# Performance work log

Measured on AMD Instinct MI355X. Metric: run time of the kernel, lower is better.

The kernel has to match this reference:

```python
"""Hybrid decoder layer with parallel head groups (Hymba-style integration).

One pre-RMSNorm sub-layer per layer. A single combined input projection of the
normalised stream is partitioned column-wise into two head groups:
  * mLSTM matrix-memory group (xLSTM): q, k, v, exponential input gate,
    sigmoid forget gate, sigmoid output gate, SiLU gate path; chunkwise-parallel
    stabilised matrix-memory recurrence; per-head RMSNorm.
  * Mamba-2 SSD group: z gate, x/B/C (depthwise causal conv + SiLU), dt; grouped
    B/C heads; chunked state-space-duality scan; gated RMSNorm.
Both group outputs are concatenated over head groups and mapped back by one
output projection; plain residual add; one final RMSNorm.

Inputs:  x (BATCH, SEQ, D_MODEL) float32 plus per-layer parameters stacked on a
leading DEPTH axis. Output: (BATCH, SEQ, D_MODEL).
"""
import jax, jax.numpy as jnp
from jax import lax
import numpy as np

D_MODEL = 1024
BATCH = 4
SEQ = 8192
DEPTH = 1

D_INNER = 2 * D_MODEL
M_WIDTH = D_INNER // 2
M_HEADS = 4
M_DV = M_WIDTH // M_HEADS
M_DQK = M_DV // 2
M_QK = M_HEADS * M_DQK
M_CHUNK = 128
GATE_CAP = 15.0
S_WIDTH = D_INNER - M_WIDTH
S_HEADDIM = 64
S_HEADS = S_WIDTH // S_HEADDIM
S_GROUPS = 2
S_STATE = 128
S_CONV = 4
S_CHUNK = 128
S_CONV_CH = S_WIDTH + 2 * S_GROUPS * S_STATE
EPS = 1e-6

IN_SIZES = (M_QK, M_QK, M_WIDTH, M_HEADS, M_HEADS, M_WIDTH, M_WIDTH, S_WIDTH, S_CONV_CH, S_HEADS)
D_IN_PROJ = sum(IN_SIZES)
SPLIT_POINTS = tuple(int(p) for p in np.cumsum(IN_SIZES)[:-1])


def rms_norm(x, w):
    xf = x.astype(jnp.float32)
    y = xf * lax.rsqrt(jnp.mean(xf * xf, axis=-1, keepdims=True) + EPS)
    return (y * w.astype(jnp.float32)).astype(x.dtype)


def soft_cap(u):
    return GATE_CAP * jnp.tanh(u / GATE_CAP)


def mlstm_chunkwise(q, k, v, log_i, log_f):
    """Stabilised mLSTM, chunkwise-parallel.
    q, k: (B,T,H,DQK); v: (B,T,H,DV); log_i, log_f: (B,T,H) float32.
    Returns h_tilde = (C_t q_t) / max(|n_t . q_t|, exp(-m_t)) as (B,T,H,DV) float32."""
    f32 = jnp.float32
    Bsz, T = q.shape[0], q.shape[1]
    L = M_CHUNK
    NC = T // L
    q = q.astype(f32).reshape(Bsz, NC, L, M_HEADS, M_DQK) * (M_DQK ** -0.5)
    k = k.astype(f32).reshape(Bsz, NC, L, M_HEADS, M_DQK)
    v = v.astype(f32).reshape(Bsz, NC, L, M_HEADS, M_DV)
    li = log_i.reshape(Bsz, NC, L, M_HEADS).transpose(0, 3, 1, 2)
    lf = log_f.reshape(Bsz, NC, L, M_HEADS).transpose(0, 3, 1, 2)
    b = jnp.cumsum(lf, axis=-1)
    b_last = b[..., -1]
    g = b_last[..., None] - b + li
    g_max = jnp.max(g, axis=-1)
    w = jnp.exp(g - g_max[..., None])
    C_loc = jnp.einsum('bhcs,bcshk,bcshv->cbhkv', w, k, v)
    n_loc = jnp.einsum('bhcs,bcshk->cbhk', w, k)

    def step(carry, inp):
        C, n, m = carry
        a, gm, Cl, nl = inp
        m_new = jnp.maximum(a + m, gm)
        s_old = jnp.exp(a + m - m_new)
        s_loc = jnp.exp(gm - m_new)
        C_new = s_old[..., None, None] * C + s_loc[..., None, None] * Cl
        n_new = s_old[..., None] * n + s_loc[..., None] * nl
        return (C_new, n_new, m_new), (C, n, m)

    init = (jnp.zeros((Bsz, M_HEADS, M_DQK, M_DV), f32),
            jnp.zeros((Bsz, M_HEADS, M_DQK), f32),
            jnp.zeros((Bsz, M_HEADS), f32))
    xs = (jnp.moveaxis(b_last, 2, 0), jnp.moveaxis(g_max, 2, 0), C_loc, n_loc)
    _, (C_prev, n_prev, m_prev) = lax.scan(step, init, xs)
    m_prev = jnp.moveaxis(m_prev, 0, 2)

    causal = jnp.tril(jnp.ones((L, L), dtype=bool))
    D = b[..., :, None] - b[..., None, :] + li[..., None, :]
    D = jnp.where(causal, D, -jnp.inf)
    m_inter = b + m_prev[..., None]
    m_j = jnp.maximum(m_inter, jnp.max(D, axis=-1))
    S = jnp.einsum('bcjhk,bcshk->bhcjs', q, k) * jnp.exp(D - m_j[..., None])
    num = jnp.einsum('bhcjs,bcshv->bcjhv', S, v)
    den = jnp.sum(S, axis=-1)
    inter_scale = jnp.exp(m_inter - m_j)
    num = num + jnp.einsum('bcjhk,cbhkv->bcjhv', q, C_prev) * inter_scale.transpose(0, 2, 3, 1)[..., None]
    den = den + jnp.einsum('bcjhk,cbhk->bhcj', q, n_prev) * inter_scale
    denom = jnp.maximum(jnp.abs(den), jnp.exp(-m_j))
    h = num / denom.transpose(0, 2, 3, 1)[..., None]
    return h.reshape(Bsz, T, M_HEADS, M_DV)


def causal_depthwise_conv(u, w, b):
    kern = jnp.transpose(w)[:, None, :].astype(u.dtype)
    out = lax.conv_general_dilated(u, kern, window_strides=(1,), padding=[(S_CONV - 1, 0)],
                                   dimension_numbers=('NWC', 'WIO', 'NWC'),
                                   feature_group_count=u.shape[-1])
    return out + b.astype(u.dtype)


def ssd_chunked(x, dt, A, Bm, Cm):
    """Mamba-2 SSD scan. x (B,T,H,P); dt (B,T,H) f32; A (H,) negative f32;
    Bm, Cm (B,T,G,N). Returns y (B,T,H,P) float32 (without D skip)."""
    f32 = jnp.float32
    Bsz, T = x.shape[0], x.shape[1]
    L = S_CHUNK
    NC = T // L
    R = S_HEADS // S_GROUPS
    x = x.astype(f32).reshape(Bsz, NC, L, S_GROUPS, R, S_HEADDIM)
    dt = dt.reshape(Bsz, NC, L, S_GROUPS, R)
    Bm = Bm.astype(f32).reshape(Bsz, NC, L, S_GROUPS, S_STATE)
    Cm = Cm.astype(f32).reshape(Bsz, NC, L, S_GROUPS, S_STATE)
    a = (dt * A.reshape(S_GROUPS, R)).transpose(0, 3, 4, 1, 2)
    a_cum = jnp.cumsum(a, axis=-1)
    xdt = x * dt[..., None]
    causal = jnp.tril(jnp.ones((L, L), dtype=bool))
    decay = jnp.exp(jnp.where(causal, a_cum[..., :, None] - a_cum[..., None, :], -jnp.inf))
    CB = jnp.einsum('bclgn,bcsgn->bgcls', Cm, Bm)
    y_diag = jnp.einsum('bgcls,bgrcls,bcsgrp->bclgrp', CB, decay, xdt)
    decay_end = jnp.exp(a_cum[..., -1:] - a_cum)
    states = jnp.einsum('bcsgn,bgrcs,bcsgrp->cbgrpn', Bm, decay_end, xdt)
    chunk_decay = jnp.moveaxis(jnp.exp(a_cum[..., -1]), -1, 0)

    def step(h, inp):
        dA, s = inp
        return dA[..., None, None] * h + s, h

    h0 = jnp.zeros((Bsz, S_GROUPS, R, S_HEADDIM, S_STATE), f32)
    _, h_prev = lax.scan(step, h0, (chunk_decay, states))
    y_off = jnp.einsum('bclgn,cbgrpn,bgrcl->bclgrp', Cm, h_prev, jnp.exp(a_cum))
    return (y_diag + y_off).reshape(Bsz, T, S_HEADS, S_HEADDIM)


def setup_inputs(seed: int = 0) -> dict:
    key = jax.random.key(seed)
    ks = jax.random.split(key, 16)
    f32 = jnp.float32
    x = jax.random.normal(ks[0], (BATCH, SEQ, D_MODEL), f32)
    norm_w = 1.0 + 0.01 * jax.random.normal(ks[1], (DEPTH, D_MODEL), f32)
    w_in = jax.random.normal(ks[2], (DEPTH, D_MODEL, D_IN_PROJ), f32) * D_MODEL ** -0.5
    b_igate = 0.1 * jax.random.normal(ks[3], (DEPTH, M_HEADS), f32)
    b_fgate = jnp.linspace(3.0, 6.0, M_HEADS, dtype=f32)[None, :] + 0.1 * jax.random.normal(ks[4], (DEPTH, M_HEADS), f32)
    conv_w = jax.random.normal(ks[5], (DEPTH, S_CONV_CH, S_CONV), f32) * S_CONV ** -0.5
    conv_b = 0.01 * jax.random.normal(ks[6], (DEPTH, S_CONV_CH), f32)
    dt0 = jnp.exp(jax.random.uniform(ks[7], (DEPTH, S_HEADS), f32, minval=float(np.log(1e-3)), maxval=float(np.log(1e-1))))
    dt_bias = dt0 + jnp.log(-jnp.expm1(-dt0))
    a_log = jnp.log(jax.random.uniform(ks[8], (DEPTH, S_HEADS), f32, minval=1.0, maxval=16.0))
    d_skip = 1.0 + 0.1 * jax.random.normal(ks[9], (DEPTH, S_HEADS), f32)
    mlstm_norm_w = 1.0 + 0.01 * jax.random.normal(ks[10], (DEPTH, M_WIDTH), f32)
    ssd_norm_w = 1.0 + 0.01 * jax.random.normal(ks[11], (DEPTH, S_WIDTH), f32)
    w_out = jax.random.normal(ks[12], (DEPTH, D_INNER, D_MODEL), f32) * D_INNER ** -0.5
    final_norm_w = 1.0 + 0.01 * jax.random.normal(ks[13], (D_MODEL,), f32)
    return {"x": x, "norm_w": norm_w, "w_in": w_in, "b_igate": b_igate, "b_fgate": b_fgate,
            "conv_w": conv_w, "conv_b": conv_b, "dt_bias": dt_bias, "a_log": a_log,
            "d_skip": d_skip, "mlstm_norm_w": mlstm_norm_w, "ssd_norm_w": ssd_norm_w,
            "w_out": w_out, "final_norm_w": final_norm_w}


def reference(x, norm_w, w_in, b_igate, b_fgate, conv_w, conv_b, dt_bias, a_log, d_skip,
              mlstm_norm_w, ssd_norm_w, w_out, final_norm_w):
    f32 = jnp.float32
    dtype = x.dtype
    Bsz, T = x.shape[0], x.shape[1]
    for l in range(DEPTH):
        h = rms_norm(x, norm_w[l])
        proj = h @ w_in[l]
        q, k, v, i_pre, f_pre, o_pre, z_m, z_s, xbc, dt_raw = jnp.split(proj, SPLIT_POINTS, axis=-1)

        log_i = soft_cap(i_pre.astype(f32) + b_igate[l].astype(f32))
        log_f = jax.nn.log_sigmoid(soft_cap(f_pre.astype(f32) + b_fgate[l].astype(f32)))
        hm = mlstm_chunkwise(q.reshape(Bsz, T, M_HEADS, M_DQK),
                             k.reshape(Bsz, T, M_HEADS, M_DQK),
                             v.reshape(Bsz, T, M_HEADS, M_DV), log_i, log_f)
        hm = hm * lax.rsqrt(jnp.mean(hm * hm, axis=-1, keepdims=True) + EPS)
        hm = hm.reshape(Bsz, T, M_WIDTH) * mlstm_norm_w[l].astype(f32)
        hm = hm * jax.nn.sigmoid(o_pre.astype(f32)) * jax.nn.silu(z_m.astype(f32))

        xbc = jax.nn.silu(causal_depthwise_conv(xbc, conv_w[l], conv_b[l]))
        xs, Bm, Cm = jnp.split(xbc, (S_WIDTH, S_WIDTH + S_GROUPS * S_STATE), axis=-1)
        xs = xs.reshape(Bsz, T, S_HEADS, S_HEADDIM)
        dt = jax.nn.softplus(dt_raw.astype(f32) + dt_bias[l].astype(f32))
        A = -jnp.exp(a_log[l].astype(f32))
        y = ssd_chunked(xs, dt, A,
                        Bm.reshape(Bsz, T, S_GROUPS, S_STATE),
                        Cm.reshape(Bsz, T, S_GROUPS, S_STATE))
        y = y + d_skip[l].astype(f32)[:, None] * xs.astype(f32)
        y = y.reshape(Bsz, T, S_WIDTH) * jax.nn.silu(z_s.astype(f32))
        yg = y.reshape(Bsz, T, S_GROUPS, S_WIDTH // S_GROUPS)
        yg = yg * lax.rsqrt(jnp.mean(yg * yg, axis=-1, keepdims=True) + EPS)
        y = yg.reshape(Bsz, T, S_WIDTH) * ssd_norm_w[l].astype(f32)

        mix = jnp.concatenate([hm, y], axis=-1).astype(dtype)
        x = x + mix @ w_out[l]
    return rms_norm(x, final_norm_w)
```

## Files before the change

### kernel.hip

```cpp
#include <hip/hip_runtime.h>
#include <hip/hip_cooperative_groups.h>
#include <cstdio>
namespace cg = cooperative_groups;

#define LAS __attribute__((address_space(3)))
typedef unsigned short u16;
typedef short bf16x8 __attribute__((ext_vector_type(8)));
typedef float f32x4 __attribute__((ext_vector_type(4)));
typedef float f32x2 __attribute__((ext_vector_type(2)));
typedef unsigned u32x4 __attribute__((ext_vector_type(4)));
typedef unsigned u32x2 __attribute__((ext_vector_type(2)));
typedef __bf16 bf16x2_t __attribute__((ext_vector_type(2)));

#ifndef ONE_LAUNCH
#define ONE_LAUNCH 1
#endif

constexpr int T = 32768, DM = 1024, SEQ = 8192, NCH = 64, CL = 128;
constexpr int DIN = 6680;
constexpr int LDP = 6656;
constexpr int PQ = 0, PK = 512, PV = 1024, PZM = 2048, PO = 3072, PZS = 4096, PX = 5120, PBM = 6144, PCM = 6400;
constexpr int NGT = 32;
constexpr float EPS = 1e-6f, CAP = 15.0f;
constexpr int NTHR = 512;
constexpr int LDS_BYTES = 163840;

constexpr size_t WS_WTIN = 0;
constexpr size_t WS_WTOUT = WS_WTIN + (size_t)LDP * DM * 2;
constexpr size_t WS_G = WS_WTOUT + (size_t)1024 * 2048 * 2;
constexpr size_t WS_NLOC = WS_G + (size_t)T * NGT * 4;
constexpr size_t WS_MBL = WS_NLOC + (size_t)1024 * 128 * 4;
constexpr size_t WS_MGM = WS_MBL + 4096;
constexpr size_t WS_MPREV = WS_MGM + 4096;
constexpr size_t WS_SDEC = WS_MPREV + 4096;
constexpr size_t WS_BAR = WS_SDEC + 16384;
constexpr size_t WS_RSG = WS_BAR + 16384;
constexpr size_t WS_LU = WS_RSG + (size_t)T * 2 * 4;
constexpr size_t WS_LB = WS_LU + (size_t)1024 * 128 * 4;
constexpr size_t WS_SG = WS_LB + (size_t)1024 * 128 * 4;
constexpr size_t WS_H = WS_SG + (size_t)512 * 2048 * 4;
constexpr size_t WS_P = WS_H + (size_t)T * DM * 2;
constexpr size_t WS_END = WS_P + (size_t)T * LDP * 2;

struct Params {
    const float *x, *norm_w, *w_in, *b_i, *b_f, *conv_w, *conv_b, *dt_bias, *a_log, *d_skip, *mnw, *snw, *w_out, *fnw;
    float* out; unsigned char* ws; int ph_lo, ph_hi;
};

__device__ __forceinline__ unsigned pk2(float lo, float hi) { f32x2 v = {lo, hi}; bf16x2_t b = __builtin_convertvector(v, bf16x2_t); return __builtin_bit_cast(unsigned, b); }
__device__ __forceinline__ u16 f2bf(float f) { return (u16)(pk2(f, 0.f) & 0xffffu); }
__device__ __forceinline__ float bf2f(u16 b) { return __uint_as_float((unsigned)b << 16); }
__device__ __forceinline__ float bflo(unsigned u) { return __uint_as_float(u << 16); }
__device__ __forceinline__ float bfhi(unsigned u) { return __uint_as_float(u & 0xffff0000u); }
__device__ __forceinline__ void unpack8(const u32x4 v, float* f) {
    f[0] = bflo(v.x); f[1] = bfhi(v.x); f[2] = bflo(v.y); f[3] = bfhi(v.y); f[4] = bflo(v.z); f[5] = bfhi(v.z); f[6] = bflo(v.w); f[7] = bfhi(v.w);
}
__device__ __forceinline__ float wave_sum(float v) {
#pragma unroll
    for (int o = 1; o < 64; o <<= 1) v += __shfl_xor(v, o);
    return v;
}
__device__ __forceinline__ float siluf(float v) { return v * __builtin_amdgcn_rcpf(1.f + __expf(-v)); }
__device__ __forceinline__ float sigmf(float v) { return __builtin_amdgcn_rcpf(1.f + __expf(-v)); }
__device__ __forceinline__ float softplusf(float v) { return fmaxf(v, 0.f) + log1pf(expf(-fabsf(v))); }
__device__ __forceinline__ float softcap(float v) { return CAP * tanhf(v * (1.0f / CAP)); }
#define LDS_WAIT() asm volatile("s_waitcnt lgkmcnt(0)" ::: "memory")

template <int MT, int NT, int KS>
__device__ __forceinline__ void mma_lds(f32x4 (&acc)[MT][NT], const LAS u16* A, int lda, const LAS u16* B, int ldb, int lane) {
    const int r = lane & 15, q = lane >> 4;
#pragma unroll
    for (int ks = 0; ks < KS; ++ks) {
        asm volatile("" ::: "memory");
        bf16x8 a[MT], b[NT];
#pragma unroll
        for (int m = 0; m < MT; ++m) a[m] = *(const LAS bf16x8*)(A + (m * 16 + r) * lda + ks * 32 + q * 8);
#pragma unroll
        for (int n = 0; n < NT; ++n) b[n] = *(const LAS bf16x8*)(B + (n * 16 + r) * ldb + ks * 32 + q * 8);
#pragma unroll
        for (int m = 0; m < MT; ++m)
#pragma unroll
            for (int n = 0; n < NT; ++n) acc[m][n] = __builtin_amdgcn_mfma_f32_16x16x32_bf16(a[m], b[n], acc[m][n], 0, 0, 0);
    }
}


typedef short v4i16_t __attribute__((ext_vector_type(4)));
__device__ __forceinline__ bf16x8 frag_tr(const LAS u16* X, int ld, int k0, int n0, int lane) {
    const int g = lane >> 4, a = lane & 15;
    const LAS u16* p0 = X + (k0 + 8 * g + (a >> 2)) * ld + n0 + (a & 3) * 4;
    const v4i16_t lo = __builtin_amdgcn_ds_read_tr16_b64_v4i16((LAS v4i16_t*)p0);
    const v4i16_t hi = __builtin_amdgcn_ds_read_tr16_b64_v4i16((LAS v4i16_t*)(p0 + 4 * ld));
    return __builtin_shufflevector(lo, hi, 0, 1, 2, 3, 4, 5, 6, 7);
}
template <int MT, int NT, int KS>
__device__ __forceinline__ void mma_lds_bt(f32x4 (&acc)[MT][NT], const LAS u16* A, int lda, const LAS u16* B, int ldb, int lane) {
    const int r = lane & 15, q = lane >> 4;
#pragma unroll
    for (int ks = 0; ks < KS; ++ks) {
        asm volatile("" ::: "memory");
        bf16x8 a[MT], b[NT];
#pragma unroll
        for (int m = 0; m < MT; ++m) a[m] = *(const LAS bf16x8*)(A + (m * 16 + r) * lda + ks * 32 + q * 8);
#pragma unroll
        for (int n = 0; n < NT; ++n) b[n] = frag_tr(B, ldb, ks * 32, n * 16, lane);
#pragma unroll
        for (int m = 0; m < MT; ++m)
#pragma unroll
            for (int n = 0; n < NT; ++n) acc[m][n] = __builtin_amdgcn_mfma_f32_16x16x32_bf16(a[m], b[n], acc[m][n], 0, 0, 0);
    }
}
template <int MT, int NT, int KS>
__device__ __forceinline__ void mma_lds_tt(f32x4 (&acc)[MT][NT], const LAS u16* A, int lda, const LAS u16* B, int ldb, int lane) {
#pragma unroll
    for (int ks = 0; ks < KS; ++ks) {
        asm volatile("" ::: "memory");
        bf16x8 a[MT], b[NT];
#pragma unroll
        for (int m = 0; m < MT; ++m) a[m] = frag_tr(A, lda, ks * 32, m * 16, lane);
#pragma unroll
        for (int n = 0; n < NT; ++n) b[n] = frag_tr(B, ldb, ks * 32, n * 16, lane);
#pragma unroll
        for (int m = 0; m < MT; ++m)
#pragma unroll
            for (int n = 0; n < NT; ++n) acc[m][n] = __builtin_amdgcn_mfma_f32_16x16x32_bf16(a[m], b[n], acc[m][n], 0, 0, 0);
    }
}

namespace pg8 {
constexpr int BM = 256, BK = 64, HALF = 128, HTB = HALF * BK * 2, STAGE_BYTES = 8 * HTB, NXCD = 8, WGM = 8;
__device__ __forceinline__ int lds_byte(int r, int c) { const int st = (r >> 4) * 2 + (c >> 5), rr = r & 15, cc = c & 31, ob = rr * 64 + cc * 2; return st * 1024 + (ob ^ (((ob >> 9) & 1) << 5)); }
__device__ __forceinline__ void stage_rc(int b, int& R, int& C) { const int st = b / 1024, sb = b % 1024, swz = sb ^ (((sb >> 9) & 1) << 5); R = (st >> 1) * 16 + swz / 64; C = (st & 1) * 32 + (swz % 64) / 2; }
__device__ __forceinline__ int perm32(int rho) { const int n = rho >> 4, i = rho & 15; return 8 * (i >> 2) + 4 * n + (i & 3); }
struct Unit { int pm, pn; };
struct Gemm { const u16* A; const u16* Bt; int M, N, K, lda; };
struct StaticOrder {
    int nM, nN, nwg, G, c;
    __device__ void init(int M, int N, int G_, int c_) { nM = M / BM; nN = N / BM; nwg = nM * nN; G = G_; c = c_; }
    __device__ bool next(int i, Unit& u) const {
        const long Lx = (long)i * G + c; if (Lx >= nwg) return false;
        int wgid = (int)Lx; { const int q = nwg / NXCD, r = nwg % NXCD, xcd = wgid % NXCD, off = wgid / NXCD; wgid = (xcd < r ? xcd * (q + 1) : r * (q + 1) + (xcd - r) * q) + off; }
        const int nig = WGM * nN, gid = wgid / nig, fm = gid * WGM, gsz = (nM - fm) < WGM ? (nM - fm) : WGM;
        u.pm = fm + ((wgid % nig) % gsz); u.pn = (wgid % nig) / gsz; return true;
    }
};
struct EpiP {
    static constexpr bool PERM = true, HORNER = false;
    u16* O; int ldc; const float* rsg;
    __device__ __forceinline__ void operator()(const f32x4 (&acc)[2][2][4][2], const Unit& u, int wr, int wc, int fr, int fq) const {
        const int row0 = u.pm * BM + wr * 64 + fr; const int col0 = u.pn * BM + wc * 32 + 8 * fq;
        if (u.pn >= 8 && u.pn < 16) {
            const int gcol = 2048 + 128 * (u.pn - 8) + wc * 32 + 8 * fq;
#pragma unroll
            for (int ai = 0; ai < 2; ++ai)
#pragma unroll
                for (int m = 0; m < 4; ++m) { u16* rowp = O + (size_t)(row0 + ai * HALF + m * 16) * ldc + gcol;
                    float gt[8];
#pragma unroll
                    for (int n = 0; n < 2; ++n)
#pragma unroll
                        for (int i = 0; i < 4; ++i) { const float zo = acc[ai][1][m][n][i]; gt[n * 4 + i] = zo * __builtin_amdgcn_rcpf((1.f + __expf(-acc[ai][0][m][n][i])) * (1.f + __expf(-zo))); }
                    u32x4 w; w.x = pk2(gt[0], gt[1]); w.y = pk2(gt[2], gt[3]); w.z = pk2(gt[4], gt[5]); w.w = pk2(gt[6], gt[7]);
                    __builtin_nontemporal_store(w, (u32x4*)rowp); }
            return;
        }
        const bool zs_tile = u.pn >= 16 && u.pn < 20;
#pragma unroll
        for (int ai = 0; ai < 2; ++ai)
#pragma unroll
            for (int m = 0; m < 4; ++m) { u16* rowp = O + (size_t)(row0 + ai * HALF + m * 16) * ldc + col0;
#pragma unroll
                for (int bj = 0; bj < 2; ++bj) { f32x4 v0 = acc[ai][bj][m][0], v1 = acc[ai][bj][m][1];
                    if (zs_tile) {
#pragma unroll
                        for (int i = 0; i < 4; ++i) { v0[i] = siluf(v0[i]); v1[i] = siluf(v1[i]); } }
                    u32x4 w; w.x = pk2(v0[0], v0[1]); w.y = pk2(v0[2], v0[3]); w.z = pk2(v1[0], v1[1]); w.w = pk2(v1[2], v1[3]);
                    __builtin_nontemporal_store(w, (u32x4*)(rowp + bj * HALF)); } }
    }
};
struct EpiOut {
    static constexpr bool PERM = true, HORNER = true;
    u16* Z; const float* res; int ldc; const float* rsg;
    __device__ __forceinline__ void operator()(const f32x4 (&acc)[2][2][4][2], const Unit& u, int wr, int wc, int fr, int fq, const LAS unsigned char* fac) const {
        const int row0 = u.pm * BM + wr * 64 + fr, col0 = u.pn * BM + wc * 32 + 8 * fq;
#pragma unroll
        for (int ai = 0; ai < 2; ++ai)
#pragma unroll
            for (int m = 0; m < 4; ++m) { u16* rowp = Z + (size_t)(row0 + ai * HALF + m * 16) * ldc + col0;
                const float r1 = ((const LAS float*)fac)[2 * (ai * HALF + wr * 64 + m * 16 + fr) + 1];
#pragma unroll
                for (int bj = 0; bj < 2; ++bj) { const f32x4 v0 = acc[ai][bj][m][0] * r1, v1 = acc[ai][bj][m][1] * r1;
                    u32x4 w; w.x = pk2(v0[0], v0[1]); w.y = pk2(v0[2], v0[3]); w.z = pk2(v1[0], v1[1]); w.w = pk2(v1[2], v1[3]);
                    *(u32x4*)(rowp + bj * HALF) = w; } }
    }
};

template <class Epi, class Sched>
__device__ __forceinline__ void gemm_phase(LAS unsigned char* lds, const Gemm g, const Sched& S, const Epi& E) {
    const int tid = threadIdx.x, wid = __builtin_amdgcn_readfirstlane(tid >> 6), lane = tid & 63, wr = wid >> 2, wc = wid & 3, fr = lane & 15, fq = lane >> 4;
    const int K = g.K, nt = K / BK, lda = g.lda;
    unsigned voffA[2], voffB[2];
#pragma unroll
    for (int i = 0; i < 2; ++i) { int R, C; stage_rc(tid * 16 + i * 8192, R, C); const int Rb = Epi::PERM ? ((R & ~31) + perm32(R & 31)) : R;
        voffA[i] = (unsigned)(R * lda + C) * 2u; voffB[i] = (unsigned)(Rb * K + C) * 2u; }
    const size_t kstep = (size_t)(BK * 2);
    const size_t hstepA = (size_t)HALF * lda * 2, hstepB = (size_t)HALF * K * 2;
    const size_t tstepA = 2 * hstepA, tstepB = 2 * hstepB;
    const unsigned ldsw = (unsigned)wid * 1024u;
    const int aoff = lds_byte(wr * 64 + fr, fq * 8), boff = lds_byte(wc * 32 + fr, fq * 8);
#define PG8_SA(b, h) (((b) * 2 + (h)) * HTB)
#define PG8_SB(b, h) ((4 + (b) * 2 + (h)) * HTB)
#define PG8_STAGE(bufoff, gbase, voff) do { _Pragma("unroll") for (int _i = 0; _i < 2; ++_i) \
        __builtin_amdgcn_global_load_lds((const unsigned*)((const char*)(gbase) + (voff)[_i]), (LAS unsigned*)(lds + (bufoff) + ldsw + _i * 8192), 16, 0, 0); } while (0)
#define PG8_LDA(dst, b, h) do { _Pragma("unroll") for (int m = 0; m < 4; ++m) _Pragma("unroll") for (int k = 0; k < 2; ++k) dst[m][k] = *(const LAS bf16x8*)(lds + PG8_SA(b, h) + aoff + m * 2048 + k * 1024); } while (0)
#define PG8_LDB(dst, b, h) do { _Pragma("unroll") for (int n = 0; n < 2; ++n) _Pragma("unroll") for (int k = 0; k < 2; ++k) dst[n][k] = *(const LAS bf16x8*)(lds + PG8_SB(b, h) + boff + n * 2048 + k * 1024); } while (0)
#define PG8_MMA(ai, bj, At, Bt) do { __builtin_amdgcn_s_setprio(1); _Pragma("unroll") for (int m = 0; m < 4; ++m) _Pragma("unroll") for (int n = 0; n < 2; ++n) _Pragma("unroll") for (int k = 0; k < 2; ++k) \
        acc[ai][bj][m][n] = __builtin_amdgcn_mfma_f32_16x16x32_bf16(Bt[n][k], At[m][k], acc[ai][bj][m][n], 0, 0, 0); __builtin_amdgcn_s_setprio(0); } while (0)
#define PG8_WAIT_V(n) asm volatile("s_waitcnt vmcnt(" #n ")" ::: "memory")
#define PG8_WAIT_L(n) asm volatile("s_waitcnt lgkmcnt(" #n ")" ::: "memory")
#define PG8_BAR __builtin_amdgcn_s_barrier()
#define PG8_SCHED __builtin_amdgcn_sched_barrier(0)
    Unit cur, nxt; int ui = 0;
    if (!S.next(0, cur)) return;
    f32x4 acc[2][2][4][2];
#pragma unroll
    for (int a = 0; a < 2; ++a)
#pragma unroll
        for (int b = 0; b < 2; ++b)
#pragma unroll
            for (int m = 0; m < 4; ++m)
#pragma unroll
                for (int n = 0; n < 2; ++n) acc[a][b][m][n] = (f32x4){0.f, 0.f, 0.f, 0.f};
    bf16x8 At[4][2], B0[2][2], B1[2][2];
    const char* cA = (const char*)g.A + (size_t)cur.pm * tstepA; const char* cB = (const char*)g.Bt + (size_t)cur.pn * tstepB;
#define PG8_AK(t_) ((size_t)(t_) * kstep)
#define PG8_HLOAD(u_) do { if constexpr (Epi::HORNER) { __builtin_amdgcn_global_load_lds((const unsigned*)(E.rsg + 2 * (size_t)(u_).pm * BM + tid), (LAS unsigned*)(lds + STAGE_BYTES + (ui & 1) * 2048 + wid * 256), 4, 0, 0); } } while (0)
#define PG8_HSCALE(second_) do { _Pragma("unroll") for (int ai = 0; ai < 2; ++ai) _Pragma("unroll") for (int m = 0; m < 4; ++m) { asm volatile("" ::: "memory"); \
        const f32x2 rr_ = *(const LAS f32x2*)(lds + STAGE_BYTES + (ui & 1) * 2048 + 8 * (ai * HALF + wr * 64 + m * 16 + fr)); const float hf_ = (second_) ? rr_.x * __builtin_amdgcn_rcpf(rr_.y) : __builtin_amdgcn_rcpf(rr_.x); \
        _Pragma("unroll") for (int bj = 0; bj < 2; ++bj) _Pragma("unroll") for (int n = 0; n < 2; ++n) acc[ai][bj][m][n] *= hf_; } } while (0)
    PG8_HLOAD(cur);
    PG8_STAGE(PG8_SB(0, 0), cB, voffB); PG8_STAGE(PG8_SA(0, 0), cA + PG8_AK(0), voffA); PG8_STAGE(PG8_SB(0, 1), cB + hstepB, voffB); PG8_STAGE(PG8_SA(0, 1), cA + PG8_AK(0) + hstepA, voffA);
    if (wr == 1) PG8_BAR;
    PG8_WAIT_V(4); PG8_BAR;
    PG8_STAGE(PG8_SB(1, 0), cB + kstep, voffB); PG8_STAGE(PG8_SA(1, 0), cA + PG8_AK(1), voffA); PG8_STAGE(PG8_SB(1, 1), cB + hstepB + kstep, voffB);
    PG8_WAIT_V(6); PG8_BAR;
    for (;;) {
        const bool has_next = S.next(ui + 1, nxt);
        const char* nA = has_next ? (const char*)g.A + (size_t)nxt.pm * tstepA : cA; const char* nB = has_next ? (const char*)g.Bt + (size_t)nxt.pn * tstepB : cB;
#pragma unroll 1
        for (int seg = 0; seg < (Epi::HORNER ? 3 : 1); ++seg) {
        const int tb = Epi::HORNER ? (seg == 0 ? 0 : (seg == 1 ? 16 : 24)) : 0, te = Epi::HORNER ? (seg == 0 ? 16 : (seg == 1 ? 24 : nt)) : nt;
        if constexpr (Epi::HORNER) { if (seg > 0) PG8_HSCALE(seg == 2); }
#pragma unroll 1
        for (int t = tb; t < te; t += 2) {
            const bool last = (t == nt - 2);
            const char* a1 = cA + PG8_AK(t + 1);
            const char* a2 = last ? nA + PG8_AK(0) : cA + PG8_AK(t + 2); const char* b2 = last ? nB : cB + (size_t)(t + 2) * kstep;
            const char* a3 = last ? nA + PG8_AK(1) : cA + PG8_AK(t + 3); const char* b3 = b2 + kstep;
            PG8_LDB(B0, 0, 0); PG8_SCHED; PG8_LDA(At, 0, 0); PG8_STAGE(PG8_SA(1, 1), a1 + hstepA, voffA);
            PG8_WAIT_L(8); PG8_BAR; PG8_WAIT_L(0); PG8_MMA(0, 0, At, B0); PG8_BAR; PG8_SCHED;
            PG8_LDB(B1, 0, 1); PG8_STAGE(PG8_SB(0, 0), b2, voffB);
            PG8_BAR; PG8_WAIT_L(0); PG8_MMA(0, 1, At, B1); PG8_BAR;
            PG8_LDA(At, 0, 1); PG8_STAGE(PG8_SA(0, 0), a2, voffA);
            PG8_BAR; PG8_WAIT_L(0); PG8_MMA(1, 0, At, B0); PG8_BAR; PG8_SCHED;
            PG8_STAGE(PG8_SB(0, 1), b2 + hstepB, voffB);
            PG8_WAIT_V(6); PG8_BAR; PG8_MMA(1, 1, At, B1); PG8_BAR;
            PG8_LDB(B0, 1, 0); PG8_SCHED; PG8_LDA(At, 1, 0); PG8_STAGE(PG8_SA(0, 1), a2 + hstepA, voffA);
            PG8_WAIT_L(8); PG8_BAR; PG8_WAIT_L(0); PG8_MMA(0, 0, At, B0); PG8_BAR; PG8_SCHED;
            PG8_LDB(B1, 1, 1); PG8_STAGE(PG8_SB(1, 0), b3, voffB);
            PG8_BAR; PG8_WAIT_L(0); PG8_MMA(0, 1, At, B1); PG8_BAR;
            PG8_LDA(At, 1, 1); PG8_STAGE(PG8_SA(1, 0), a3, voffA);
            PG8_BAR; PG8_WAIT_L(0); PG8_MMA(1, 0, At, B0); PG8_BAR; PG8_SCHED;
            PG8_STAGE(PG8_SB(1, 1), b3 + hstepB, voffB);
            PG8_WAIT_V(6); PG8_BAR; PG8_MMA(1, 1, At, B1); PG8_BAR;
        }
        }
        if constexpr (Epi::HORNER) E(acc, cur, wr, wc, fr, fq, lds + STAGE_BYTES + (ui & 1) * 2048); else E(acc, cur, wr, wc, fr, fq);
        if (!has_next) break;
#pragma unroll
        for (int a = 0; a < 2; ++a)
#pragma unroll
            for (int b = 0; b < 2; ++b)
#pragma unroll
                for (int m = 0; m < 4; ++m)
#pragma unroll
                    for (int n = 0; n < 2; ++n) acc[a][b][m][n] = (f32x4){0.f, 0.f, 0.f, 0.f};
        cur = nxt; cA = nA; cB = nB; ++ui;
        PG8_HLOAD(cur);
    }
    PG8_WAIT_V(0);
    if (wr == 0) PG8_BAR;
    PG8_BAR;
#undef PG8_AK
#undef PG8_HLOAD
#undef PG8_HSCALE
#undef PG8_SA
#undef PG8_SB
#undef PG8_STAGE
#undef PG8_LDA
#undef PG8_LDB
#undef PG8_MMA
#undef PG8_WAIT_V
#undef PG8_WAIT_L
#undef PG8_BAR
#undef PG8_SCHED
}
}

#include <hip/hip_runtime.h>
#include <cstdio>

#define XB_TMO      128
#define XB_XCNT(j)  (256  + 64 * (j))
#define XB_XSUB(j)  (1280 + 64 * (j))
#define XB_XGEN(j)  (2304 + 64 * (j))
#define XB_TOP      3328
#define XB_TOPGEN   3392
#define XCD_BAR_WORDS 3456
#define XB_SPIN_CAP (1u << 18)

__device__ __forceinline__ unsigned xb_ld(unsigned* p)              { return __hip_atomic_load(p, __ATOMIC_RELAXED, __HIP_MEMORY_SCOPE_AGENT); }
__device__ __forceinline__ unsigned xb_add(unsigned* p, unsigned v) { return __hip_atomic_fetch_add(p, v, __ATOMIC_RELAXED, __HIP_MEMORY_SCOPE_AGENT); }
__device__ __forceinline__ unsigned xb_xcc_id() { return (unsigned)__builtin_amdgcn_s_getreg((3 << 11) | 20) & 0xFu; }
#define XB_SPIN(cond, bar) do { unsigned _sp = 0; while (cond) { __builtin_amdgcn_s_sleep(1); \
    if ((++_sp & 255u) == 0u) { if (xb_ld(&(bar)[XB_TMO])) break; if (_sp > XB_SPIN_CAP) { atomicAdd(&(bar)[XB_TMO], 1u); break; } } } } while (0)

struct XcdBarrier {
    unsigned* bar; unsigned x;
    volatile LAS unsigned* st;
};

__device__ __forceinline__ XcdBarrier xcd_barrier_post(unsigned* bar, volatile LAS unsigned* st) {
    XcdBarrier b; b.bar = bar; b.x = xb_xcc_id(); b.st = st;
    if (threadIdx.x == 0) (void)xb_add(&bar[XB_XCNT(b.x)], 1u);
    return b;
}
__device__ __forceinline__ void xcd_barrier_complete(unsigned* bar, unsigned x, unsigned& nloc, unsigned& nx) {
    const unsigned G = gridDim.x * gridDim.y * gridDim.z;
    unsigned sum, cnt, mine, sp = 0u;
    for (;;) {
        sum = 0u; cnt = 0u; mine = 0u;
#pragma unroll
        for (unsigned j = 0; j < 16; ++j) { const unsigned c = xb_ld(&bar[XB_XCNT(j)]); sum += c; cnt += (c > 0u) ? 1u : 0u; mine = (j == x) ? c : mine; }
        if (sum == G) break;
        __builtin_amdgcn_s_sleep(1);
        if ((++sp & 255u) == 0u) { if (xb_ld(&bar[XB_TMO])) break; if (sp > XB_SPIN_CAP) { atomicAdd(&bar[XB_TMO], 1u); break; } }
    }
    nloc = mine > 0u ? mine : 1u; nx = cnt > 0u ? cnt : 1u;
}

__device__ __forceinline__ void xcd_barrier(const XcdBarrier& b) {
    asm volatile("s_waitcnt vmcnt(0)" ::: "memory");
    __syncthreads();
    if (threadIdx.x == 0) {
        unsigned* bar = b.bar;
        __builtin_amdgcn_s_waitcnt(0);
        unsigned nloc = b.st[0], nx = b.st[1];
        if (nloc == 0u) { xcd_barrier_complete(bar, b.x, nloc, nx); b.st[0] = nloc; b.st[1] = nx; }
        const unsigned old = xb_add(&bar[XB_XSUB(b.x)], 1u);
        const unsigned gen = old / nloc;
        if (old + 1u == (gen + 1u) * nloc) {
            __builtin_amdgcn_fence(__ATOMIC_RELEASE, "agent");
            asm volatile("s_waitcnt vmcnt(0)" ::: "memory");
            const unsigned og = xb_add(&bar[XB_TOP], 1u);
            const unsigned tg = og / nx;
            if (og + 1u == (tg + 1u) * nx) xb_add(&bar[XB_TOPGEN], 1u);
            else XB_SPIN(xb_ld(&bar[XB_TOPGEN]) == tg, bar);
            __builtin_amdgcn_fence(__ATOMIC_ACQUIRE, "agent");
            xb_add(&bar[XB_XGEN(b.x)], 1u);
            asm volatile("s_waitcnt vmcnt(0)" ::: "memory");
        } else {
            XB_SPIN(xb_ld(&bar[XB_XGEN(b.x)]) == gen, bar);
            __builtin_amdgcn_fence(__ATOMIC_ACQUIRE, "agent");
            asm volatile("s_waitcnt vmcnt(0)" ::: "memory");
        }
    }
    __syncthreads();
}

__device__ __forceinline__ int src_col(int n) {
    if (n < 2048) return n;
    if (n < 4096) { const int cb = (n - 2048) >> 8, off = (n - 2048) & 255;
        return off < 128 ? 2056 + 128 * cb + off : 3080 + 128 * cb + (off - 128); }
    if (n < 5120) return 4104 + (n - 4096);
    return 5128 + (n - 5120);
}
__device__ __forceinline__ void transpose_item(const float* W, int ldw, int K, int srccol, u16* WT, int dstrow, LAS float* scr, int k0, int lane, int k0src, const float* rs) {
#pragma unroll 8
    for (int i = 0; i < 32; ++i) { const int kk = 2 * i + (lane >> 5); float v = W[(size_t)(k0src + kk) * ldw + srccol + (lane & 31)]; if (rs) v *= rs[k0 + kk]; scr[kk * 33 + (lane & 31)] = v; }
    LDS_WAIT();
    const int c = lane & 7;
#pragma unroll
    for (int j = 0; j < 4; ++j) { const int n = (lane >> 3) + 8 * j; const LAS float* s = scr + (8 * c) * 33 + n;
        u32x4 o; o.x = pk2(s[0 * 33], s[1 * 33]); o.y = pk2(s[2 * 33], s[3 * 33]); o.z = pk2(s[4 * 33], s[5 * 33]); o.w = pk2(s[6 * 33], s[7 * 33]);
        *(u32x4*)(WT + (size_t)(dstrow + n) * K + k0 + 8 * c) = o; }
    LDS_WAIT();
}

__device__ __forceinline__ void phase0(const Params& p, LAS unsigned char* lds) {
    const int tid = threadIdx.x, lane = tid & 63, wave = tid >> 6;
    const int gw = blockIdx.x * 8 + wave, NGW = gridDim.x * 8;
    u16* WtIn = (u16*)(p.ws + WS_WTIN); u16* WtOut = (u16*)(p.ws + WS_WTOUT);
    {
        LAS float* scr = (LAS float*)(lds + wave * 16384);
        constexpr int I_IN = 16 * 208, I_OUT = 32 * 32;
        for (int it = gw; it < I_IN + I_OUT; it += NGW) {
            if (it < I_IN) { const int kb = it / 208, nb = it % 208; transpose_item(p.w_in, DIN, 1024, src_col(32 * nb), WtIn, 32 * nb, scr, 64 * kb, lane, 64 * kb, nullptr); }
            else { const int r = it - I_IN; const int kb = r / 32, nb = r % 32; transpose_item(p.w_out, 1024, 2048, 32 * nb, WtOut, 32 * nb, scr, 64 * kb, lane, 64 * kb, kb >= 16 ? p.snw - 1024 : nullptr); }
        }
    }
    __syncthreads();
    LAS float* wg = (LAS float*)lds;
    for (int idx = tid; idx < 1024 * 24; idx += NTHR) {
        const int k = idx / 24, gc = idx % 24; const int col = gc < 8 ? 2048 + gc : 6664 + (gc - 8);
        const float v = p.w_in[(size_t)k * DIN + col];
        const int ln = (k & 255) >> 2, e = k & 3, j = k >> 8, c4 = gc >> 2, cm = gc & 3;
        wg[((((j * 4 + e) * 6 + c4) * 64 + ln) << 2) + cm] = v;
    }
    __syncthreads();
    u16* H = (u16*)(p.ws + WS_H); float* G = (float*)(p.ws + WS_G);
    f32x4 nw[4];
#pragma unroll
    for (int j = 0; j < 4; ++j) nw[j] = ((const f32x4*)p.norm_w)[lane + 64 * j];
    f32x4 vn[2][4];
#pragma unroll
    for (int r = 0; r < 2; ++r)
#pragma unroll
        for (int j = 0; j < 4; ++j) vn[r][j] = __builtin_nontemporal_load((const f32x4*)(p.x + (size_t)(2 * gw + r) * DM) + lane + 64 * j);
    for (int pr = gw; pr < T / 2; pr += NGW) {
        f32x4 v[2][4];
#pragma unroll
        for (int r = 0; r < 2; ++r)
#pragma unroll
            for (int j = 0; j < 4; ++j) v[r][j] = vn[r][j];
        { const int prn = (pr + NGW < T / 2) ? pr + NGW : pr;
#pragma unroll
          for (int r = 0; r < 2; ++r)
#pragma unroll
            for (int j = 0; j < 4; ++j) vn[r][j] = __builtin_nontemporal_load((const f32x4*)(p.x + (size_t)(2 * prn + r) * DM) + lane + 64 * j); }
#pragma unroll
        for (int r = 0; r < 2; ++r) {
            float s = 0.f;
#pragma unroll
            for (int j = 0; j < 4; ++j) s += (v[r][j].x * v[r][j].x + v[r][j].y * v[r][j].y) + (v[r][j].z * v[r][j].z + v[r][j].w * v[r][j].w);
            const float rstd = rsqrtf(wave_sum(s) * (1.f / DM) + EPS);
            u32x2* o8 = (u32x2*)(H + (size_t)(2 * pr + r) * DM) + lane;
#pragma unroll
            for (int j = 0; j < 4; ++j) { v[r][j] = v[r][j] * rstd * nw[j]; u32x2 o; o.x = pk2(v[r][j].x, v[r][j].y); o.y = pk2(v[r][j].z, v[r][j].w); o8[64 * j] = o; }
        }
        f32x2 a2[2][12];
#pragma unroll
        for (int i = 0; i < 12; ++i) { a2[0][i] = (f32x2){0.f, 0.f}; a2[1][i] = (f32x2){0.f, 0.f}; }
#pragma unroll
        for (int j = 0; j < 4; ++j)
#pragma unroll
            for (int e = 0; e < 4; ++e) {
                asm volatile("" ::: "memory");
#pragma unroll
                for (int c4 = 0; c4 < 6; ++c4) {
                    const f32x4 w = *(const LAS f32x4*)(wg + ((((j * 4 + e) * 6 + c4) * 64 + lane) << 2));
                    const f32x2 wlo = {w.x, w.y}, whi = {w.z, w.w};
                    const f32x2 h0 = {v[0][j][e], v[0][j][e]}, h1 = {v[1][j][e], v[1][j][e]};
                    a2[0][c4 * 2] = __builtin_elementwise_fma(h0, wlo, a2[0][c4 * 2]); a2[0][c4 * 2 + 1] = __builtin_elementwise_fma(h0, whi, a2[0][c4 * 2 + 1]);
                    a2[1][c4 * 2] = __builtin_elementwise_fma(h1, wlo, a2[1][c4 * 2]); a2[1][c4 * 2 + 1] = __builtin_elementwise_fma(h1, whi, a2[1][c4 * 2 + 1]);
                } }
        float a[48];
#pragma unroll
        for (int i = 0; i < 24; ++i) { a[i] = a2[0][i >> 1][i & 1]; a[24 + i] = a2[1][i >> 1][i & 1]; }
        float b24[24], b12[12], b6[6], b3[3];
        { const bool hi = (lane & 32) != 0;
#pragma unroll
          for (int i = 0; i < 24; ++i) { const float snd = hi ? a[i] : a[i + 24], kp = hi ? a[i + 24] : a[i]; b24[i] = kp + __shfl_xor(snd, 32); } }
        { const bool hi = (lane & 16) != 0;
#pragma unroll
          for (int i = 0; i < 12; ++i) { const float snd = hi ? b24[i] : b24[i + 12], kp = hi ? b24[i + 12] : b24[i]; b12[i] = kp + __shfl_xor(snd, 16); } }
        { const bool hi = (lane & 8) != 0;
#pragma unroll
          for (int i = 0; i < 6; ++i) { const float snd = hi ? b12[i] : b12[i + 6], kp = hi ? b12[i + 6] : b12[i]; b6[i] = kp + __shfl_xor(snd, 8); } }
        { const bool hi = (lane & 4) != 0;
#pragma unroll
          for (int i = 0; i < 3; ++i) { const float snd = hi ? b6[i] : b6[i + 3], kp = hi ? b6[i + 3] : b6[i]; b3[i] = kp + __shfl_xor(snd, 4); } }
#pragma unroll
        for (int i = 0; i < 3; ++i) { b3[i] += __shfl_xor(b3[i], 2); b3[i] += __shfl_xor(b3[i], 1); }
        if ((lane & 3) == 0) {
            const int base = ((lane >> 5) & 1) * 24 + ((lane >> 4) & 1) * 12 + ((lane >> 3) & 1) * 6 + ((lane >> 2) & 1) * 3;
#pragma unroll
            for (int i = 0; i < 3; ++i) { const int idx = base + i; const int r = idx / 24, gc = idx % 24; G[(size_t)(2 * pr + r) * NGT + gc] = b3[i]; }
        }
    }
}

__device__ __forceinline__ float scan128_sum(float v, LAS float* s_tot) {
    const int lane = threadIdx.x & 63;
#pragma unroll
    for (int o = 1; o < 64; o <<= 1) { const float t = __shfl_up(v, o); if (lane >= o) v += t; }
    if (threadIdx.x == 63) *s_tot = v;
    __syncthreads();
    if (threadIdx.x >= 64 && threadIdx.x < 128) v += *s_tot;
    return v;
}
__device__ __forceinline__ float scan128_max(float v, LAS float* s_tot) {
    const int lane = threadIdx.x & 63;
#pragma unroll
    for (int o = 1; o < 64; o <<= 1) { const float t = __shfl_up(v, o); if (lane >= o) v = fmaxf(v, t); }
    if (threadIdx.x == 63) *s_tot = v;
    __syncthreads();
    if (threadIdx.x >= 64 && threadIdx.x < 128) v = fmaxf(v, *s_tot);
    return v;
}
__device__ __forceinline__ void mlstm_gates(float ipr, float fpr, LAS float* s_li, LAS float* s_lf, LAS float* s_b) {
    const int tid = threadIdx.x;
    float lf = 0.f;
    if (tid < CL) {
        const float fc = softcap(fpr);
        s_li[tid] = softcap(ipr);
        lf = fminf(fc, 0.f) - log1pf(expf(-fabsf(fc)));
    }
    const float b = scan128_sum(lf, s_lf);
    if (tid < CL) s_b[tid] = b;
    __syncthreads();
}
__device__ __forceinline__ void ssd_gates(const Params& p, int t0, int g, LAS float* s_dt, LAS float* s_ac, LAS float* s_tmp) {
    const int tid = threadIdx.x, lane = tid & 63, hh = tid >> 6, head = g * 8 + hh; const float* G = (const float*)(p.ws + WS_G);
    const float g0 = G[(size_t)(t0 + lane) * NGT + 8 + head], g1 = G[(size_t)(t0 + lane + 64) * NGT + 8 + head];
    const float db = p.dt_bias[head], A = -expf(p.a_log[head]);
    float carry = 0.f;
#pragma unroll
    for (int hf = 0; hf < 2; ++hf) { const int s = lane + 64 * hf;
        const float dtv = softplusf((hf ? g1 : g0) + db);
        float v = dtv * A;
#pragma unroll
        for (int o = 1; o < 64; o <<= 1) { const float t = __shfl_up(v, o); if (lane >= o) v += t; }
        v += carry; carry = __shfl(v, 63);
        s_dt[hh * 128 + s] = dtv; s_ac[hh * 128 + s] = v; }
    __syncthreads();
}
struct ConvW { f32x4 w[8]; float b[8]; };
__device__ __forceinline__ void conv_load(const Params& p, int ch, ConvW& cw) {
#pragma unroll
    for (int i = 0; i < 8; ++i) { cw.w[i] = ((const f32x4*)p.conv_w)[ch + i]; cw.b[i] = p.conv_b[ch + i]; }
}
__device__ __forceinline__ void conv8(const u16* P, const ConvW& cw, int t, int tl, int ch, float* out) {
    u32x4 v[4];
#pragma unroll
    for (int w = 0; w < 4; ++w) { const int d = 3 - w, dd = (tl >= d) ? d : 0; v[w] = *(const u32x4*)(P + (size_t)(t - dd) * LDP + PX + ch); }
    float acc[8];
#pragma unroll
    for (int i = 0; i < 8; ++i) acc[i] = cw.b[i];
#pragma unroll
    for (int w = 0; w < 4; ++w) { const float m = (tl >= 3 - w) ? 1.f : 0.f; float f[8]; unpack8(v[w], f);
#pragma unroll
        for (int i = 0; i < 8; ++i) acc[i] += f[i] * (cw.w[i][w] * m); }
#pragma unroll
    for (int i = 0; i < 8; ++i) out[i] = siluf(acc[i]);
}


__device__ __forceinline__ void conv_roll_load(const u16* P, int t0, int tl0, int s0, int ch, u32x4* raw) {
#pragma unroll
    for (int k = 0; k < 11; ++k) { const int tl = tl0 + s0 - 3 + k; const int rr = tl >= 0 ? t0 + s0 - 3 + k : t0; raw[k] = *(const u32x4*)(P + (size_t)rr * LDP + PX + ch); }
}
__device__ __forceinline__ void conv_roll_row(const u32x4* raw, const ConvW& cw, int j, float m0, float* acc) {
#pragma unroll
    for (int e = 0; e < 8; ++e) acc[e] = cw.b[e];
#pragma unroll
    for (int w = 0; w < 4; ++w) { const float mm = (j + w < 3) ? m0 : 1.f; float f[8]; unpack8(raw[j + w], f);
#pragma unroll
        for (int e = 0; e < 8; ++e) acc[e] += f[e] * (cw.w[e][w] * mm); }
#pragma unroll
    for (int e = 0; e < 8; ++e) acc[e] = siluf(acc[e]);
}

constexpr int LP = 136;
struct M2Pre { float ipr, fpr; u32x4 kv[4], vv[8]; };
__device__ __forceinline__ void m2_load(const Params& p, int item, M2Pre& r) {
    const int tid = threadIdx.x, h = item & 3, t0 = (item >> 2) * CL, ss = tid >> 2, part = tid & 3;
    const u16* P = (const u16*)(p.ws + WS_P); const float* G = (const float*)(p.ws + WS_G);
    r.ipr = 0.f; r.fpr = 0.f;
    if (tid < CL) { r.ipr = G[(size_t)(t0 + tid) * NGT + h]; r.fpr = G[(size_t)(t0 + tid) * NGT + 4 + h]; }
    const u16* kr = P + (size_t)(t0 + ss) * LDP + PK + h * 128 + part * 32;
    const u16* vr = P + (size_t)(t0 + ss) * LDP + PV + h * 256 + part * 64;
#pragma unroll
    for (int c = 0; c < 4; ++c) r.kv[c] = *(const u32x4*)(kr + c * 8);
#pragma unroll
    for (int c = 0; c < 8; ++c) r.vv[c] = *(const u32x4*)(vr + c * 8);
}
__device__ __forceinline__ void phase2_mlstm(const Params& p, LAS unsigned char* lds, int item, M2Pre& pre, int next_item) {
    const int tid = threadIdx.x, lane = tid & 63, wave = tid >> 6;
    const int h = item & 3, bc = item >> 2, t0 = bc * CL;
    LAS u16* KT = (LAS u16*)lds;
    LAS u16* VT = (LAS u16*)(lds + 34816);
    LAS float* sm = (LAS float*)(lds + 34816 + 67584);
    LAS float *s_li = sm, *s_lf = sm + 128, *s_b = sm + 256, *s_w = sm + 384;
    const float bi_h = p.b_i[h], bf_h = p.b_f[h];
    const int ss = tid >> 2, part = tid & 3;
    const float ipr = pre.ipr, fpr = pre.fpr;
    float li = 0.f, lf = 0.f;
    if (tid < CL) { const float fc = softcap(fpr + bf_h); li = softcap(ipr + bi_h); lf = fminf(fc, 0.f) - log1pf(expf(-fabsf(fc))); }
    const float bcum = scan128_sum(lf, s_lf);
    float uv = -3.0e38f;
    if (tid < CL) { uv = li - bcum; ((float*)(p.ws + WS_LU))[(size_t)item * 128 + tid] = uv; ((float*)(p.ws + WS_LB))[(size_t)item * 128 + tid] = bcum; }
    float um = uv;
#pragma unroll
    for (int o = 1; o < 64; o <<= 1) um = fmaxf(um, __shfl_xor(um, o));
    if (lane == 0 && wave < 2) s_li[wave] = um;
    if (tid < CL) s_w[tid] = uv;
    __syncthreads();
    const float umax = fmaxf(s_li[0], s_li[1]);
    if (tid == CL - 1) { ((float*)(p.ws + WS_MBL))[item] = bcum; ((float*)(p.ws + WS_MGM))[item] = bcum + umax; }
    (void)s_b;
    {
        const float w = expf(s_w[ss] - umax);
#pragma unroll
        for (int c = 0; c < 4; ++c) { float f[8]; unpack8(pre.kv[c], f);
            u32x4 o; o.x = pk2(f[0] * w, f[1] * w); o.y = pk2(f[2] * w, f[3] * w); o.z = pk2(f[4] * w, f[5] * w); o.w = pk2(f[6] * w, f[7] * w);
            *(LAS u32x4*)(KT + ss * LP + part * 32 + c * 8) = o; }
#pragma unroll
        for (int c = 0; c < 8; ++c) *(LAS u32x4*)(VT + ss * 264 + part * 64 + c * 8) = pre.vv[c];
    }
    m2_load(p, next_item, pre);
    __syncthreads();
    {
        f32x4 nacc = {0.f, 0.f, 0.f, 0.f};
        const bf16x8 ones = {(short)0x3F80, (short)0x3F80, (short)0x3F80, (short)0x3F80, (short)0x3F80, (short)0x3F80, (short)0x3F80, (short)0x3F80};
#pragma unroll
        for (int ks = 0; ks < 4; ++ks) nacc = __builtin_amdgcn_mfma_f32_16x16x32_bf16(ones, frag_tr(KT, LP, ks * 32, wave * 16, lane), nacc, 0, 0, 0);
        if ((lane >> 4) == 0) ((float*)(p.ws + WS_NLOC))[(size_t)item * 128 + wave * 16 + (lane & 15)] = nacc[0];
    }
    f32x4 acc[8][2];
#pragma unroll
    for (int m = 0; m < 8; ++m)
#pragma unroll
        for (int n = 0; n < 2; ++n) acc[m][n] = (f32x4){0.f, 0.f, 0.f, 0.f};
    mma_lds_tt<8, 2, 4>(acc, KT, LP, VT + wave * 32, 264, lane);
    u16* CS = (u16*)p.out + (size_t)item * 32768;
    const int r = lane & 15, q = lane >> 4;
    {
        u16* dst = CS + (wave * 32 + (q & 1) * 16 + r) * 128 + (q >> 1) * 8;
#pragma unroll
        for (int m = 0; m < 8; ++m) {
            unsigned x0 = pk2(acc[m][0][0], acc[m][0][1]), x1 = pk2(acc[m][0][2], acc[m][0][3]);
            unsigned y0 = pk2(acc[m][1][0], acc[m][1][1]), y1 = pk2(acc[m][1][2], acc[m][1][3]);
            auto s0 = __builtin_amdgcn_permlane16_swap(x0, y0, false, false); x0 = s0[0]; y0 = s0[1];
            auto s1 = __builtin_amdgcn_permlane16_swap(x1, y1, false, false); x1 = s1[0]; y1 = s1[1];
            const u32x4 o = {x0, x1, y0, y1};
            *(u32x4*)(dst + m * 16) = o;
        }
    }
    __syncthreads();
}

__device__ __forceinline__ void phase2_ssd(const Params& p, LAS unsigned char* lds, int item) {
    const int tid = threadIdx.x, lane = tid & 63, wave = tid >> 6;
    const int g = item & 1, bc = item >> 1, t0 = bc * CL, tl0 = (bc & (NCH - 1)) * CL;
    const u16* P = (const u16*)(p.ws + WS_P); u16* XC = (u16*)(p.ws + WS_H);
    LAS u16* BN = (LAS u16*)lds;
    LAS u16* XD = (LAS u16*)(lds + 34816);
    LAS float* sm = (LAS float*)(lds + 34816 + 67584);
    LAS float *s_dt = sm, *s_ac = sm + 1024;
    const int cg = tid & 31, s0 = (tid >> 5) * 8;
    u32x4 raw[11];
#define SSD2_LOAD(half) do { _Pragma("unroll") for (int k = 0; k < 11; ++k) { const int tl = tl0 + s0 - 3 + k; const int rr = tl >= 0 ? t0 + s0 - 3 + k : t0; \
        raw[k] = *(const u32x4*)(P + (size_t)rr * LDP + PX + g * 512 + (half) * 256 + cg * 8); } } while (0)
    SSD2_LOAD(0);
    ssd_gates(p, t0, g, s_dt, s_ac, sm + 2048);
    { float* sg = (float*)(p.ws + WS_SG) + (size_t)item * 2048; sg[tid] = s_dt[tid]; sg[tid + 512] = s_dt[tid + 512]; sg[1024 + tid] = s_ac[tid]; sg[1536 + tid] = s_ac[tid + 512]; }
    if (tid < 8) ((float*)(p.ws + WS_SDEC))[item * 8 + tid] = expf(s_ac[tid * 128 + 127]);
    if (tid < 256) {
        const int cgp = tid & 15, sb = (tid >> 4) * 8, chb = 1024 + g * 128 + cgp * 8;
        u32x4 rawb[11]; conv_roll_load(P, t0, tl0, sb, chb, rawb);
        ConvW cw; conv_load(p, chb, cw);
        const float m0 = (tl0 + sb - 3 >= 0) ? 1.f : 0.f;
#pragma unroll
        for (int j = 0; j < 8; ++j) { float f[8]; conv_roll_row(rawb, cw, j, m0, f);
            u32x4 o; o.x = pk2(f[0], f[1]); o.y = pk2(f[2], f[3]); o.z = pk2(f[4], f[5]); o.w = pk2(f[6], f[7]); *(LAS u32x4*)(BN + (sb + j) * LP + cgp * 8) = o; }
    }
    u16* HS = (u16*)p.out + (size_t)1024 * 32768;
    const int r = lane & 15, q = lane >> 4;
#pragma unroll 1
    for (int hb = 0; hb < 2; ++hb) {
        {
            const int ch = g * 512 + hb * 256 + cg * 8, hh = hb * 4 + (cg >> 3);
            ConvW cw; conv_load(p, ch, cw);
            const float alast = s_ac[hh * 128 + 127];
            float m0 = (tl0 + s0 - 3 >= 0) ? 1.f : 0.f;
#pragma unroll
// ... 466 lines not shown
```

Baseline: 964.3 us.

## Rework B-operand permutation and epilogue store layout for in-projection and output GEMMs

Changes how the weight rows of the B operand are permuted when staged, so that in the in-projection epilogue each lane holds contiguous 64-column spans. Lanes exchange halves with a cross-lane shuffle and write two full 16-byte rows per fragment. The output-projection GEMM drops the permutation and writes 8-byte stores directly. The weight transpose source-column mapping is changed to match. The intent is better global store coalescing in the epilogues. The cost is extra shuffles, smaller stores in EpiOut, and a tight coupling between the permutation and the transpose mapping that must stay consistent.

```diff
diff --git a/kernel.hip b/kernel.hip
--- a/kernel.hip
+++ b/kernel.hip
@@ -165,33 +165,40 @@
             return;
         }
         const bool zs_tile = u.pn >= 16 && u.pn < 20;
+        const bool lo = fr < 8; const int colb = u.pn * BM + wc * 64 + 8 * fq + (lo ? 0 : 32), rowb = u.pm * BM + wr * 64 + (fr & 7);
 #pragma unroll
         for (int ai = 0; ai < 2; ++ai)
 #pragma unroll
-            for (int m = 0; m < 4; ++m) { u16* rowp = O + (size_t)(row0 + ai * HALF + m * 16) * ldc + col0;
+            for (int m = 0; m < 4; ++m) {
+                u32x4 xy[2];
 #pragma unroll
                 for (int bj = 0; bj < 2; ++bj) { f32x4 v0 = acc[ai][bj][m][0], v1 = acc[ai][bj][m][1];
                     if (zs_tile) {
 #pragma unroll
                         for (int i = 0; i < 4; ++i) { v0[i] = siluf(v0[i]); v1[i] = siluf(v1[i]); } }
-                    u32x4 w; w.x = pk2(v0[0], v0[1]); w.y = pk2(v0[2], v0[3]); w.z = pk2(v1[0], v1[1]); w.w = pk2(v1[2], v1[3]);
-                    __builtin_nontemporal_store(w, (u32x4*)(rowp + bj * HALF)); } }
+                    xy[bj].x = pk2(v0[0], v0[1]); xy[bj].y = pk2(v0[2], v0[3]); xy[bj].z = pk2(v1[0], v1[1]); xy[bj].w = pk2(v1[2], v1[3]); }
+                const u32x4 snd = lo ? xy[1] : xy[0]; u32x4 rcv;
+                rcv.x = (unsigned)__shfl_xor((int)snd.x, 8); rcv.y = (unsigned)__shfl_xor((int)snd.y, 8); rcv.z = (unsigned)__shfl_xor((int)snd.z, 8); rcv.w = (unsigned)__shfl_xor((int)snd.w, 8);
+                const u32x4 dA = lo ? xy[0] : rcv, dB = lo ? rcv : xy[1];
+                u16* rp = O + (size_t)(rowb + ai * HALF + m * 16) * ldc + colb;
+                __builtin_nontemporal_store(dA, (u32x4*)rp);
+                __builtin_nontemporal_store(dB, (u32x4*)(rp + (size_t)8 * ldc)); }
     }
 };
 struct EpiOut {
-    static constexpr bool PERM = true, HORNER = true;
+    static constexpr bool PERM = false, HORNER = true;
     u16* Z; const float* res; int ldc; const float* rsg;
     __device__ __forceinline__ void operator()(const f32x4 (&acc)[2][2][4][2], const Unit& u, int wr, int wc, int fr, int fq, const LAS unsigned char* fac) const {
-        const int row0 = u.pm * BM + wr * 64 + fr, col0 = u.pn * BM + wc * 32 + 8 * fq;
+        const int row0 = u.pm * BM + wr * 64 + fr, col0 = u.pn * BM + wc * 32 + 4 * fq;
 #pragma unroll
         for (int ai = 0; ai < 2; ++ai)
 #pragma unroll
-            for (int m = 0; m < 4; ++m) { u16* rowp = Z + (size_t)(row0 + ai * HALF + m * 16) * ldc + col0;
+            for (int m = 0; m < 4; ++m) { const size_t off = (size_t)(row0 + ai * HALF + m * 16) * ldc + col0;
                 const float r1 = ((const LAS float*)fac)[2 * (ai * HALF + wr * 64 + m * 16 + fr) + 1];
 #pragma unroll
-                for (int bj = 0; bj < 2; ++bj) { const f32x4 v0 = acc[ai][bj][m][0] * r1, v1 = acc[ai][bj][m][1] * r1;
-                    u32x4 w; w.x = pk2(v0[0], v0[1]); w.y = pk2(v0[2], v0[3]); w.z = pk2(v1[0], v1[1]); w.w = pk2(v1[2], v1[3]);
-                    *(u32x4*)(rowp + bj * HALF) = w; } }
+                for (int bj = 0; bj < 2; ++bj)
+#pragma unroll
+                    for (int n = 0; n < 2; ++n) { const f32x4 z = acc[ai][bj][m][n] * r1; u32x2 o; o.x = pk2(z[0], z[1]); o.y = pk2(z[2], z[3]); *(u32x2*)(Z + off + bj * HALF + n * 16) = o; } }
     }
 };
 
@@ -201,11 +208,11 @@
     const int K = g.K, nt = K / BK, lda = g.lda;
     unsigned voffA[2], voffB[2];
 #pragma unroll
-    for (int i = 0; i < 2; ++i) { int R, C; stage_rc(tid * 16 + i * 8192, R, C); const int Rb = Epi::PERM ? ((R & ~31) + perm32(R & 31)) : R;
+    for (int i = 0; i < 2; ++i) { int R, C; stage_rc(tid * 16 + i * 8192, R, C); const int Rb = Epi::PERM ? ((R >> 5) * 64 + perm32(R & 31)) : R;
         voffA[i] = (unsigned)(R * lda + C) * 2u; voffB[i] = (unsigned)(Rb * K + C) * 2u; }
     const size_t kstep = (size_t)(BK * 2);
-    const size_t hstepA = (size_t)HALF * lda * 2, hstepB = (size_t)HALF * K * 2;
-    const size_t tstepA = 2 * hstepA, tstepB = 2 * hstepB;
+    const size_t hstepA = (size_t)HALF * lda * 2, hstepB = (size_t)(Epi::PERM ? 32 : HALF) * K * 2;
+    const size_t tstepA = 2 * hstepA, tstepB = (size_t)BM * K * 2;
     const unsigned ldsw = (unsigned)wid * 1024u;
     const int aoff = lds_byte(wr * 64 + fr, fq * 8), boff = lds_byte(wc * 32 + fr, fq * 8);
 #define PG8_SA(b, h) (((b) * 2 + (h)) * HTB)
@@ -381,7 +388,7 @@
 __device__ __forceinline__ int src_col(int n) {
     if (n < 2048) return n;
     if (n < 4096) { const int cb = (n - 2048) >> 8, off = (n - 2048) & 255;
-        return off < 128 ? 2056 + 128 * cb + off : 3080 + 128 * cb + (off - 128); }
+        const int w = off >> 6, hsel = (off >> 5) & 1; return (hsel ? 3080 : 2056) + 128 * cb + 32 * w; }
     if (n < 5120) return 4104 + (n - 4096);
     return 5128 + (n - 5120);
 }
```

Result: no change. 962.6 us (-0.2%).
